# Kernel tuning notes

Measured on AMD Instinct MI355X. Metric: run time of the kernel, lower is better.

Reference implementation:

```python
import functools
import jax, jax.numpy as jnp
from jax import lax
import numpy as np

D_MODEL = 1024
BATCH = 32
SEQ = 256
DEPTH = 4
DEC_BATCH = 8
DEC_SEQ = 2048
PAST_LEN = 512

GRID_W = 64
HEAD_DIM = 64
NA_HEADS = 8
NA_WIN_R = 8
NA_WIN_C = 16
GQA_HEADS = 8
GQA_KV_HEADS = 2
BRANCH_W = 512
N_BRANCH = 4
CONV_K = 3
POOL_WINDOWS = (2, 4, 8, 16)
POOL_GROUPS = 4
POOL_GW = BRANCH_W // POOL_GROUPS
N_EXPERTS = 16
EXPERT_FF = 1024
EC_CAPACITY = 2
Q_BLOCK = 128
ROPE_THETA = 10000.0
LN_EPS = 1e-6
RMS_EPS = 1e-6
N_MOD = 6
ADA_INIT = 0.5
DEEPNORM_ALPHA = (2 * DEPTH) ** 0.25
DEEPNORM_BETA = (8 * DEPTH) ** -0.25
NA_W = NA_HEADS * HEAD_DIM
GQA_QW = GQA_HEADS * HEAD_DIM
GQA_KW = GQA_KV_HEADS * HEAD_DIM
IN_SIZES = (NA_W, NA_W, NA_W, GQA_QW, GQA_KW, GQA_KW, BRANCH_W, BRANCH_W, BRANCH_W, BRANCH_W, N_BRANCH * D_MODEL)
IN_OFFSETS = tuple(int(v) for v in np.cumsum(IN_SIZES)[:-1])
IN_W = int(sum(IN_SIZES))


def layer_norm(x, g, b):
    xf = x.astype(jnp.float32)
    mu = jnp.mean(xf, -1, keepdims=True)
    var = jnp.mean(jnp.square(xf - mu), -1, keepdims=True)
    return ((xf - mu) * lax.rsqrt(var + LN_EPS) * g + b).astype(x.dtype)


def rms_norm(x, g):
    xf = x.astype(jnp.float32)
    return (xf * lax.rsqrt(jnp.mean(xf * xf, -1, keepdims=True) + RMS_EPS) * g).astype(x.dtype)


def adaln(cvec, w, b):
    return jnp.einsum("bd,dk->bk", jax.nn.silu(cvec), w) + b


def modulate(x, shift, scale):
    return x * (1 + scale) + shift


def _rotate(xh, ang):
    x1, x2 = jnp.split(xh.astype(jnp.float32), 2, axis=-1)
    cos = jnp.cos(ang)[None, :, None, :]
    sin = jnp.sin(ang)[None, :, None, :]
    return jnp.concatenate([x1 * cos - x2 * sin, x1 * sin + x2 * cos], -1)


def axial_rope(x):
    L = x.shape[1]
    t = jnp.arange(L)
    n_freq = HEAD_DIM // 4
    inv = ROPE_THETA ** (-jnp.arange(n_freq, dtype=jnp.float32) / n_freq)
    ang_r = (t // GRID_W).astype(jnp.float32)[:, None] * inv
    ang_c = (t % GRID_W).astype(jnp.float32)[:, None] * inv
    xr, xc = jnp.split(x, 2, axis=-1)
    return jnp.concatenate([_rotate(xr, ang_r), _rotate(xc, ang_c)], -1).astype(x.dtype)


def blocked_attention(q, k, v):
    B, Lq, H, dh = q.shape
    G = k.shape[2]
    R = H // G
    scale = dh ** -0.5
    nb = Lq // Q_BLOCK
    qb = q.reshape(B, nb, Q_BLOCK, G, R, dh).transpose(1, 0, 2, 3, 4, 5)

    def one_block(qi):
        s = jnp.einsum("bqgrd,bkgd->bgrqk", qi, k, preferred_element_type=jnp.float32) * scale
        p = jax.nn.softmax(s, axis=-1).astype(v.dtype)
        return jnp.einsum("bgrqk,bkgd->bqgrd", p, v)

    o = lax.map(one_block, qb)
    return o.transpose(1, 0, 2, 3, 4, 5).reshape(B, Lq, H * dh)


def neighbourhood_attention(q, k, v, kc, vc, rpb):
    B, L, H, dh = q.shape
    rows = L // GRID_W
    wr = min(NA_WIN_R, rows)
    wc = NA_WIN_C
    scale = dh ** -0.5
    qg = q.reshape(B, rows, GRID_W, H, dh).transpose(1, 0, 2, 3, 4)
    kg = k.reshape(B, rows, GRID_W, H, dh)
    vg = v.reshape(B, rows, GRID_W, H, dh)
    cols = np.arange(GRID_W)
    col_start = np.clip(cols - wc // 2, 0, GRID_W - wc)
    col_idx = col_start[:, None] + np.arange(wc)[None, :]
    col_rel = col_idx - cols[:, None] + (NA_WIN_C - 1)
    row_starts = jnp.asarray(np.clip(np.arange(rows) - wr // 2, 0, rows - wr), jnp.int32)
    row_ids = jnp.arange(rows, dtype=jnp.int32)

    def one_row(args):
        qr, r, rs = args
        k_rows = lax.dynamic_slice_in_dim(kg, rs, wr, axis=1)
        v_rows = lax.dynamic_slice_in_dim(vg, rs, wr, axis=1)
        k_win = k_rows[:, :, col_idx]
        v_win = v_rows[:, :, col_idx]
        row_rel = rs + jnp.arange(wr) - r + (NA_WIN_R - 1)
        bias = rpb[:, row_rel[:, None, None], col_rel[None, :, :]]
        s_loc = jnp.einsum("bqhd,biqjhd->bhqij", qr, k_win, preferred_element_type=jnp.float32) * scale
        s_loc = s_loc + bias.transpose(0, 2, 1, 3)[None]
        s_ctx = jnp.einsum("bqhd,bphd->bhqp", qr, kc, preferred_element_type=jnp.float32) * scale
        s = jnp.concatenate([s_loc.reshape(B, H, GRID_W, wr * wc), s_ctx], axis=-1)
        p = jax.nn.softmax(s, axis=-1).astype(v.dtype)
        p_loc = p[..., : wr * wc].reshape(B, H, GRID_W, wr, wc)
        p_ctx = p[..., wr * wc:]
        return (jnp.einsum("bhqij,biqjhd->bqhd", p_loc, v_win)
                + jnp.einsum("bhqp,bphd->bqhd", p_ctx, vc))

    o = lax.map(one_row, (qg, row_ids, row_starts))
    return o.transpose(1, 0, 2, 3, 4).reshape(B, L, H * dh)


def short_conv(xb, xc, xh, w, b):
    u = xc * xh
    y = lax.conv_general_dilated(u, w[:, None, :], window_strides=(1,),
                                 padding=[(CONV_K // 2, CONV_K // 2)],
                                 dimension_numbers=("NWC", "WIO", "NWC"),
                                 feature_group_count=BRANCH_W) + b
    return xb * y


def multiscale_pool(u, w_grp, scale):
    B, L, _ = u.shape
    uf = u.astype(jnp.float32)
    cs = jnp.concatenate([jnp.zeros((B, 1, BRANCH_W), jnp.float32), jnp.cumsum(uf, axis=1)], axis=1)
    t = jnp.arange(L)
    outs = []
    for g, win in enumerate(POOL_WINDOWS):
        lo = jnp.clip(t - win // 2, 0, L)
        hi = jnp.clip(t + win // 2, 0, L)
        sl = slice(g * POOL_GW, (g + 1) * POOL_GW)
        csg = cs[..., sl]
        cnt = (hi - lo).astype(jnp.float32)[None, :, None]
        outs.append((csg[:, hi] - csg[:, lo]) / cnt - uf[..., sl])
    pooled = jnp.stack(outs, axis=2).astype(u.dtype)
    mixed = jnp.einsum("blgc,gcd->blgd", pooled, w_grp)
    return mixed.reshape(B, L, BRANCH_W) * scale


def merge_branches(branches, gate_logits, w_branch, w_out):
    B, L, _ = gate_logits.shape
    bstack = jnp.stack(branches, axis=2)
    proj = jnp.einsum("blnc,ncd->blnd", bstack, w_branch)
    gates = jax.nn.sigmoid(gate_logits.reshape(B, L, N_BRANCH, D_MODEL))
    merged = jnp.sum(gates * proj, axis=2)
    return jnp.einsum("bld,de->ble", merged, w_out)


def split_inputs(h, w_in):
    return jnp.split(jnp.einsum("bld,dk->blk", h, w_in), IN_OFFSETS, axis=-1)


def mixer_context(h, p):
    B, L, _ = h.shape
    (na_q, na_k, na_v, g_q, g_k, g_v, cv_b, cv_c, cv_h, pl_u, gate_logits) = split_inputs(h, p["w_in"])
    na_q = na_q.reshape(B, L, NA_HEADS, HEAD_DIM)
    na_k = na_k.reshape(B, L, NA_HEADS, HEAD_DIM)
    na_v = na_v.reshape(B, L, NA_HEADS, HEAD_DIM)
    o_na = blocked_attention(na_q, na_k, na_v)
    g_q = rms_norm(g_q.reshape(B, L, GQA_HEADS, HEAD_DIM), p["qn_g"])
    g_k = rms_norm(g_k.reshape(B, L, GQA_KV_HEADS, HEAD_DIM), p["kn_g"])
    g_v = g_v.reshape(B, L, GQA_KV_HEADS, HEAD_DIM)
    o_gqa = blocked_attention(g_q, g_k, g_v)
    o_conv = short_conv(cv_b, cv_c, cv_h, p["conv_w"], p["conv_b"])
    o_pool = multiscale_pool(pl_u, p["pool_w"], p["pool_scale"])
    y = merge_branches((o_na, o_gqa, o_conv, o_pool), gate_logits, p["w_branch"], p["w_out"])
    return y, (na_k, na_v, g_k, g_v)


def mixer_latent(h, p, na_kc, na_vc, gqa_kc, gqa_vc):
    B, L, _ = h.shape
    (na_q, na_k, na_v, g_q, g_k, g_v, cv_b, cv_c, cv_h, pl_u, gate_logits) = split_inputs(h, p["w_in"])
    o_na = neighbourhood_attention(na_q.reshape(B, L, NA_HEADS, HEAD_DIM),
                                   na_k.reshape(B, L, NA_HEADS, HEAD_DIM),
                                   na_v.reshape(B, L, NA_HEADS, HEAD_DIM),
                                   na_kc, na_vc, p["na_rpb"])
    g_q = axial_rope(rms_norm(g_q.reshape(B, L, GQA_HEADS, HEAD_DIM), p["qn_g"]))
    g_k = axial_rope(rms_norm(g_k.reshape(B, L, GQA_KV_HEADS, HEAD_DIM), p["kn_g"]))
    g_v = g_v.reshape(B, L, GQA_KV_HEADS, HEAD_DIM)
    o_gqa = blocked_attention(g_q, jnp.concatenate([g_k, gqa_kc], axis=1),
                              jnp.concatenate([g_v, gqa_vc], axis=1))
    o_conv = short_conv(cv_b, cv_c, cv_h, p["conv_w"], p["conv_b"])
    o_pool = multiscale_pool(pl_u, p["pool_w"], p["pool_scale"])
    y = merge_branches((o_na, o_gqa, o_conv, o_pool), gate_logits, p["w_branch"], p["w_out"])
    return y, None


def expert_choice_moe(x, w_router, w_gate, w_up, w_down):
    B, L, D = x.shape
    n = B * L
    cap = EC_CAPACITY * n // N_EXPERTS
    xt = x.reshape(n, D)
    aff = jax.nn.softmax(jnp.einsum("nd,de->ne", xt, w_router, preferred_element_type=jnp.float32), axis=-1)
    g, idx = lax.top_k(aff.T, cap)
    xs = xt[idx]
    hdn = jax.nn.silu(jnp.einsum("ecd,edf->ecf", xs, w_gate)) * jnp.einsum("ecd,edf->ecf", xs, w_up)
    ye = jnp.einsum("ecf,efd->ecd", hdn, w_down) * g[..., None].astype(x.dtype)
    y = jnp.zeros_like(xt).at[idx.reshape(-1)].add(ye.reshape(-1, D))
    return y.reshape(B, L, D)


def post_norm_layer(x, mod, mix_fn, p):
    shift1, scale1, gate1, shift2, scale2, gate2 = jnp.split(mod, N_MOD, axis=-1)
    y_mix, ctx = mix_fn(modulate(x, shift1, scale1))
    x = layer_norm(DEEPNORM_ALPHA * x + gate1 * y_mix, p["ln1_g"], p["ln1_b"])
    y_ff = expert_choice_moe(modulate(x, shift2, scale2), p["w_router"], p["w_gate"], p["w_up"], p["w_down"])
    x = layer_norm(DEEPNORM_ALPHA * x + gate2 * y_ff, p["ln2_g"], p["ln2_b"])
    return x, ctx


def setup_inputs(seed: int = 0) -> dict:
    key = jax.random.key(seed)
    ks = jax.random.split(key, 32)
    nrm = lambda k, s: jax.random.normal(k, s, jnp.float32)
    D = D_MODEL
    return {
        "x_prompt": nrm(ks[0], (BATCH, SEQ, D)),
        "x_sample": nrm(ks[1], (DEC_BATCH, DEC_SEQ, D)),
        "cache_na_k": nrm(ks[2], (DEC_BATCH, DEPTH, PAST_LEN, NA_HEADS, HEAD_DIM)),
        "cache_na_v": nrm(ks[3], (DEC_BATCH, DEPTH, PAST_LEN, NA_HEADS, HEAD_DIM)),
        "cache_gqa_k": nrm(ks[4], (DEC_BATCH, DEPTH, PAST_LEN, GQA_KV_HEADS, HEAD_DIM)),
        "cache_gqa_v": nrm(ks[5], (DEC_BATCH, DEPTH, PAST_LEN, GQA_KV_HEADS, HEAD_DIM)),
        "c": nrm(ks[6], (DEC_BATCH, D)),
# ... rest of the reference not shown
```

## Files before the change

### kernel.hip

```cpp
#include <hip/hip_runtime.h>
#include <cstdio>
#include <cstdint>

#ifndef MK_ONE_LAUNCH
#define MK_ONE_LAUNCH 1
#endif

#define LAS __attribute__((address_space(3)))
typedef unsigned short bf16_t;
typedef short bf16x8 __attribute__((ext_vector_type(8)));
typedef float f32x4 __attribute__((ext_vector_type(4)));
typedef float f32x16 __attribute__((ext_vector_type(16)));
typedef unsigned u32x4 __attribute__((ext_vector_type(4)));
typedef unsigned u32x2 __attribute__((ext_vector_type(2)));

constexpr int D = 1024, NCTX = 8192, NLAT = 16384, NTOK = 24576, DEPTH = 4, INW = 8448;
constexpr int C_NAQ = 0, C_NAK = 512, C_NAV = 1024, C_GQ = 1536, C_GK = 2048, C_GV = 2176, C_CVB = 2304, C_CVC = 2816, C_CVH = 3328, C_PLU = 3840, C_GATE = 4352;
constexpr int BRW = 2048;
constexpr float ALPHA = 1.6817928305074290f;
constexpr float LOG2E = 1.4426950408889634f;
constexpr float C2 = 0.125f * 1.4426950408889634f;
constexpr size_t O_X = 0, O_SNAK = (size_t)NTOK * D, O_SNAV = O_SNAK + 16777216, O_SGK = O_SNAV + 16777216, O_SGV = O_SGK + 4194304, O_END = O_SGV + 4194304;
constexpr size_t MiB = 1u << 20;
constexpr size_t WS_CTL = 0, CTL_BYTES = 1 * MiB;
// ... 478 lines not shown
    bf16_t* op = u.o + (size_t)(wid * 32 + r32) * u.opitch + 4 * hh;
#pragma unroll
    for (int g = 0; g < 4; ++g) {
        u32x2 w; w.x = cvt_pk_bf16(o0[4 * g] * inv, o0[4 * g + 1] * inv); w.y = cvt_pk_bf16(o0[4 * g + 2] * inv, o0[4 * g + 3] * inv); *(u32x2*)(op + 8 * g) = w;
        u32x2 x; x.x = cvt_pk_bf16(o1[4 * g] * inv, o1[4 * g + 1] * inv); x.y = cvt_pk_bf16(o1[4 * g + 2] * inv, o1[4 * g + 3] * inv); *(u32x2*)(op + 32 + 8 * g) = x;
    }
#undef ATT_LOAD
#undef ATT_WRITE
#undef ATT_SYNC
#undef ATT_COMPUTE
}

template <int VAR> __device__ __forceinline__ void ph_attention(const Args& a, int l, LAS unsigned char* lds, int G, int bx) {
    const bf16_t* BIG = (const bf16_t*)(a.ws + WS_BIG); bf16_t* BR = VAR ? (bf16_t*)(a.ws + WS_H) : (bf16_t*)(a.ws + WS_BR); const int BRW_ = VAR ? 1024 : BRW;
    for (int i = 0;; ++i) {
        const int au = i * G + bx; if (au >= 1536) break;
        AUnit u; u.k1 = nullptr; u.v1 = nullptr; u.pitch1 = 0; u.nt1 = 0; u.na = 0; u.qrow0 = 0; u.krow0 = 0; u.rpb = nullptr; u.pitch0 = INW;
        if (au < 512) {
            const int b = au >> 6, h = (au >> 3) & 7, qb = au & 7; const size_t rq = (size_t)NCTX + b * 2048 + qb * 256, rk = (size_t)NCTX + b * 2048;
            u.q = BIG + rq * INW + C_GQ + h * 64; u.o = BR + rq * BRW_ + 512 + h * 64;
            u.k0 = BIG + rk * INW + C_GK + (h >> 2) * 64; u.v0 = BIG + rk * INW + C_GV + (h >> 2) * 64; u.nt0 = 32;
            const size_t co = (size_t)((b * 4 + l) * 512) * 128 + (h >> 2) * 64;
            u.k1 = (const bf16_t*)(a.ws + WS_CGK) + co; u.v1 = (const bf16_t*)(a.ws + WS_CGV) + co; u.pitch1 = 128; u.nt1 = 8;
        } else if (au < 1024) {
            const int a2 = au - 512, b = a2 >> 6, h = (a2 >> 3) & 7, rq4 = a2 & 7; const size_t rq = (size_t)NCTX + b * 2048 + rq4 * 256;
            u.q = BIG + rq * INW + C_NAQ + h * 64; u.o = BR + rq * BRW_ + h * 64;
            u.qrow0 = 4 * rq4; u.krow0 = min(max(4 * rq4 - 4, 0), 24); const int kend = min(max(4 * rq4 - 1, 0), 24) + 8; u.nt0 = kend - u.krow0;
            const size_t rk = (size_t)NCTX + b * 2048 + u.krow0 * 64;
            u.k0 = BIG + rk * INW + C_NAK + h * 64; u.v0 = BIG + rk * INW + C_NAV + h * 64;
            const size_t co = (size_t)((b * 4 + l) * 512) * 512 + h * 64;
            u.k1 = (const bf16_t*)(a.ws + WS_CNAK) + co; u.v1 = (const bf16_t*)(a.ws + WS_CNAV) + co; u.pitch1 = 512; u.nt1 = 8;
            u.na = 1; u.rpb = a.in[I_RPB] + (size_t)(l * 8 + h) * 465;
        } else {
            const int a3 = au - 1024, kind = a3 >> 8, b = (a3 & 255) >> 3, h = a3 & 7; const size_t rq = (size_t)b * 256;
            if (kind == 0) { u.q = BIG + rq * INW + C_NAQ + h * 64; u.k0 = BIG + rq * INW + C_NAK + h * 64; u.v0 = BIG + rq * INW + C_NAV + h * 64; u.o = BR + rq * BRW_ + h * 64; }
            else { u.q = BIG + rq * INW + C_GQ + h * 64; u.k0 = BIG + rq * INW + C_GK + (h >> 2) * 64; u.v0 = BIG + rq * INW + C_GV + (h >> 2) * 64; u.o = BR + rq * BRW_ + 512 + h * 64; }
            u.nt0 = 4;
        }
        u.opitch = BRW_; if (u.na) attn_unit<VAR, true>(lds, u); else attn_unit<VAR, false>(lds, u);
    }
}

__device__ __forceinline__ void transpose_item(const float* W, int K, int N, void* WT, int mode, LAS float* scr, int item, int lane, bool fp8 = false, int ncols = 0) {
    const int nblk = (ncols ? ncols : N) >> 5, kb = item / nblk, nb = item - kb * nblk, k0 = kb << 6, n0 = nb << 5;
#pragma unroll 8
    for (int i = 0; i < 32; ++i) { const int kk = 2 * i + (lane >> 5); scr[kk * 33 + (lane & 31)] = W[(size_t)(k0 + kk) * N + n0 + (lane & 31)]; }
    LDS_WAIT();
    const int c = lane & 7;
#pragma unroll
    for (int j = 0; j < 4; ++j) { const int n = (lane >> 3) + 8 * j, nn = n0 + n; const int orow = mode == 0 ? nn : (((nn >> 7) << 8) + (nn & 127) + (mode == 2 ? 128 : 0));
        const LAS float* s = scr + (8 * c) * 33 + n;
        if (fp8) { u32x2 o; o.x = cvt4_fp8(s[0 * 33] * W8_SCALE, s[1 * 33] * W8_SCALE, s[2 * 33] * W8_SCALE, s[3 * 33] * W8_SCALE); o.y = cvt4_fp8(s[4 * 33] * W8_SCALE, s[5 * 33] * W8_SCALE, s[6 * 33] * W8_SCALE, s[7 * 33] * W8_SCALE);
            *(u32x2*)((unsigned char*)WT + (size_t)orow * K + k0 + 8 * c) = o; }
        else { u32x4 o; o.x = cvt_pk_bf16(s[0 * 33], s[1 * 33]); o.y = cvt_pk_bf16(s[2 * 33], s[3 * 33]); o.z = cvt_pk_bf16(s[4 * 33], s[5 * 33]); o.w = cvt_pk_bf16(s[6 * 33], s[7 * 33]);
            *(u32x4*)((bf16_t*)WT + (size_t)orow * K + k0 + 8 * c) = o; } }
    LDS_WAIT();
}
constexpr int NI_WINB = 16 * 136, NI_WIN8 = 16 * 128, NI_WIN = NI_WINB + NI_WIN8, NI_BR = 3 * 256, NI_WO = 512, NI_E = 16 * 512, LAYER_ITEMS = NI_WIN + NI_BR + NI_WO + 3 * NI_E;
constexpr int NT_ITEMS = DEPTH * LAYER_ITEMS, NF_ITEMS = 1024, NC_ITEMS = 40960, P0_ITEMS = NT_ITEMS + NF_ITEMS + NC_ITEMS;

__device__ __forceinline__ void ph_prologue(const Args& a, LAS unsigned char* lds, int G, int bx, int tid, int wave, int lane) {
    { const int gt = bx * 512 + tid;
      if (gt < 1024) { const int pos = gt >> 4, f = gt & 15; const double invd = exp10(-(double)f * 0.25);
          const float ang = (float)pos * (float)invd; const double x = (double)ang;
          const double k = rint(x * 0.15915494309189535); const double r = fma(-k, 6.283185307179586, x) - k * 2.4492935982947064e-16;
          const double r2 = r * r; double ts = r, ss = r, tc = 1.0, sc = 1.0;
          for (int q = 1; q <= 14; ++q) { ts *= -r2 / (double)((2 * q) * (2 * q + 1)); ss += ts; tc *= -r2 / (double)((2 * q - 1) * (2 * q)); sc += tc; }
          float* rt = (float*)(a.ws + WS_ROPE); rt[2 * gt] = (float)sc; rt[2 * gt + 1] = (float)ss; } }
    if (bx < 384) {
        LAS float* sil = (LAS float*)lds; LAS float* part = (LAS float*)(lds + 36864);
        for (int i = tid; i < 9 * 1024; i += 512) { const int r = i >> 10, d = i & 1023; const float cv = r == 0 ? a.in[I_CCTX][d] : a.in[I_C][(r - 1) * 1024 + d]; sil[i] = cv * sigmoidf_(cv); }
        __syncthreads();
        for (int it = bx; it < 384; it += G) { const int l = it / 96, cg = it - l * 96;
            float acc[9];
#pragma unroll
            for (int r = 0; r < 9; ++r) acc[r] = 0.f;
            const float* wp = a.in[I_WADA] + ((size_t)l * 1024 + wave * 128) * 6144 + cg * 64 + lane;
#pragma unroll 8
            for (int d = 0; d < 128; ++d) { const float wv = wp[(size_t)d * 6144];
#pragma unroll
                for (int r = 0; r < 9; ++r) acc[r] += sil[r * 1024 + wave * 128 + d] * wv; }
#pragma unroll
            for (int r = 0; r < 9; ++r) part[(wave * 9 + r) * 64 + lane] = acc[r];
            __syncthreads();
            for (int i = tid; i < 576; i += 512) { const int r = i >> 6, col = i & 63; float s = a.in[I_BADA][l * 6144 + cg * 64 + col];
#pragma unroll
                for (int w = 0; w < 8; ++w) s += part[(w * 9 + r) * 64 + col];
                ((float*)(a.ws + WS_MOD))[(size_t)(l * 9 + r) * 6144 + cg * 64 + col] = s; }
            __syncthreads();
        }
    }
    __syncthreads();
    LAS float* scr = (LAS float*)(lds + wave * 16384);
    const int gw = bx * 8 + wave, NGW = G * 8;
    for (int it = gw; it < P0_ITEMS; it += NGW) {
        if (it < NT_ITEMS) {
            const int l = it / LAYER_ITEMS; int r = it - l * LAYER_ITEMS;
            if (r < NI_WINB) { transpose_item(a.in[I_WIN] + (size_t)l * 1024 * INW, 1024, INW, (bf16_t*)(a.ws + WS_WI) + (size_t)l * INW * 1024, 0, scr, r, lane, false, C_GATE); continue; } r -= NI_WINB;
            if (r < NI_WIN8) { transpose_item(a.in[I_WIN] + (size_t)l * 1024 * INW + C_GATE, 1024, INW, a.ws + WS_WI8 + (size_t)l * 4096 * 1024, 0, scr, r, lane, true, 4096); continue; } r -= NI_WIN8;
            if (r < NI_BR) { const int n = r >> 8; transpose_item(a.in[I_WBR] + (size_t)(l * 4 + n) * 512 * 1024, 512, 1024, (bf16_t*)(a.ws + WS_WBR) + (size_t)(l * 4 + n) * 1024 * 512, 0, scr, r & 255, lane); continue; } r -= NI_BR;
            if (r < NI_WO) { transpose_item(a.in[I_WOUT] + (size_t)l * 1024 * 1024, 1024, 1024, (bf16_t*)(a.ws + WS_WO) + (size_t)l * 1024 * 1024, 0, scr, r, lane); continue; } r -= NI_WO;
            const int which = r / NI_E; r -= which * NI_E; const int e = r >> 9; r &= 511; const size_t le = (size_t)(l * 16 + e);
            if (which == 0) transpose_item(a.in[I_WG] + le * 1048576, 1024, 1024, a.ws + WS_WGU8 + le * 2097152, 1, scr, r, lane, true);
            else if (which == 1) transpose_item(a.in[I_WU] + le * 1048576, 1024, 1024, a.ws + WS_WGU8 + le * 2097152, 2, scr, r, lane, true);
            else transpose_item(a.in[I_WDN] + le * 1048576, 1024, 1024, a.ws + WS_WD8 + le * 1048576, 0, scr, r, lane, true);
        } else if (it < NT_ITEMS + NF_ITEMS) {
            const int r = it - NT_ITEMS, l = r >> 8, g = (r >> 6) & 3, cb = (r >> 4) & 3, db = r & 15, c0 = cb * 32, d0 = db * 64;
            const float* pw = a.in[I_POOLW] + ((size_t)(l * 4 + g) * 128 + c0) * 128;
#pragma unroll 8
            for (int q = 0; q < 64; ++q) scr[lane + 64 * q] = pw[lane + 64 * q];
            LDS_WAIT();
            float acc[32];
#pragma unroll
            for (int ci = 0; ci < 32; ++ci) acc[ci] = 0.f;
            const float* wb = a.in[I_WBR] + ((size_t)(l * 4 + 3) * 512 + g * 128) * 1024 + d0 + lane; const float* ps = a.in[I_POOLS] + l * 512 + g * 128;
            for (int j = 0; j < 128; ++j) { const float wv = wb[(size_t)j * 1024] * ps[j];
#pragma unroll
                for (int ci = 0; ci < 32; ++ci) acc[ci] += scr[ci * 128 + j] * wv; }
            bf16_t* o = (bf16_t*)(a.ws + WS_WBR) + ((size_t)(l * 4 + 3) * 1024 + d0 + lane) * 512 + g * 128 + c0;
#pragma unroll
            for (int q = 0; q < 4; ++q) { u32x4 w; w.x = cvt_pk_bf16(acc[8 * q], acc[8 * q + 1]); w.y = cvt_pk_bf16(acc[8 * q + 2], acc[8 * q + 3]); w.z = cvt_pk_bf16(acc[8 * q + 4], acc[8 * q + 5]); w.w = cvt_pk_bf16(acc[8 * q + 6], acc[8 * q + 7]);
                *(u32x4*)(o + 8 * q) = w; }
            LDS_WAIT();
        } else {
            int r = it - NT_ITEMS - NF_ITEMS; const float* src; bf16_t* dst;
            if (r < 16384) { src = a.in[I_CNAK]; dst = (bf16_t*)(a.ws + WS_CNAK); }
            else if (r < 32768) { r -= 16384; src = a.in[I_CNAV]; dst = (bf16_t*)(a.ws + WS_CNAV); }
            else if (r < 36864) { r -= 32768; src = a.in[I_CGK]; dst = (bf16_t*)(a.ws + WS_CGK); }
            else { r -= 36864; src = a.in[I_CGV]; dst = (bf16_t*)(a.ws + WS_CGV); }
            const size_t e0 = (size_t)r * 512 + lane * 8; const f32x4 x0 = *(const f32x4*)(src + e0), x1 = *(const f32x4*)(src + e0 + 4);
            u32x4 w; w.x = cvt_pk_bf16(x0[0], x0[1]); w.y = cvt_pk_bf16(x0[2], x0[3]); w.z = cvt_pk_bf16(x1[0], x1[1]); w.w = cvt_pk_bf16(x1[2], x1[3]);
            *(u32x4*)(dst + e0) = w;
        }
    }
}

__device__ __forceinline__ float sum16(float v) { v += __shfl_xor(v, 1); v += __shfl_xor(v, 2); v += __shfl_xor(v, 4); v += __shfl_xor(v, 8); return v; }
__device__ __forceinline__ float sum32(float v) { v = sum16(v); v += __shfl_xor(v, 16); return v; }
__device__ __forceinline__ void ph_x(const Args& a, int l, int gw, int NGW, int lane) {
    const float* mod = (const float*)(a.ws + WS_MOD); bf16_t* H = (bf16_t*)(a.ws + WS_H);
    const int* slot = (const int*)(a.ws + WS_SLOT); const float* aff = (const float*)(a.ws + WS_AFF); const bf16_t* YE = (const bf16_t*)(a.ws + WS_YE);
    const int s = lane & 31, r = lane >> 5;
    for (int t0 = gw * 2; t0 < NTOK; t0 += NGW * 2) {
        const int tok = t0 + r, mr = modrow_of_tok(tok); float* xo = a.out + (size_t)tok * D + 8 * s; bf16_t* xb = (bf16_t*)(a.ws + WS_XB) + (size_t)tok * D + 8 * s; f32x4 x[8];
        if (l == 0) { const float* xi = (tok < NCTX ? a.in[I_XP] + (size_t)tok * D : a.in[I_XS] + (size_t)(tok - NCTX) * D) + 8 * s;
#pragma unroll
            for (int c = 0; c < 4; ++c) { x[2 * c] = *(const f32x4*)(xi + 256 * c); x[2 * c + 1] = *(const f32x4*)(xi + 256 * c + 4); }
        } else {
#pragma unroll
            for (int c = 0; c < 4; ++c) { const u32x4 w = *(const u32x4*)(xb + 256 * c); x[2 * c] = (f32x4){h16lo(w.x), h16hi(w.x), h16lo(w.y), h16hi(w.y)}; x[2 * c + 1] = (f32x4){h16lo(w.z), h16hi(w.z), h16lo(w.w), h16hi(w.w)}; }
            f32x4 acc[8];
#pragma unroll
            for (int j = 0; j < 8; ++j) acc[j] = (f32x4){0.f, 0.f, 0.f, 0.f};
            int sl = -1; float af = 0.f; if (s < 16) { sl = slot[tok * 16 + s]; af = aff[tok * 16 + s]; }
            unsigned m = (unsigned)(__ballot(sl >= 0) >> (32 * r)) & 0xffffu;
            const int ebase = tok < NCTX ? 0 : 16384, ecap = tok < NCTX ? 1024 : 2048;
            while (__any(m != 0u)) {
                const bool valid = m != 0u; const int e = valid ? __builtin_ctz(m) : 0; m &= m - 1u;
                const int si = __shfl(sl, (lane & 32) + e); const float g = valid ? __shfl(af, (lane & 32) + e) : 0.f;
                const bf16_t* yr = YE + (size_t)(ebase + e * ecap + (valid ? si : 0)) * D + 8 * s;
#pragma unroll
                for (int c = 0; c < 4; ++c) { const u32x4 w = *(const u32x4*)(yr + 256 * c);
                    acc[2 * c][0] += g * bflo(w.x); acc[2 * c][1] += g * bfhi(w.x); acc[2 * c][2] += g * bflo(w.y); acc[2 * c][3] += g * bfhi(w.y);
                    acc[2 * c + 1][0] += g * bflo(w.z); acc[2 * c + 1][1] += g * bfhi(w.z); acc[2 * c + 1][2] += g * bflo(w.w); acc[2 * c + 1][3] += g * bfhi(w.w); }
            }
            const float* mp = mod + (size_t)((l - 1) * 9 + mr) * 6144 + 5 * 1024 + 8 * s; float s1 = 0.f;
#pragma unroll
            for (int c = 0; c < 4; ++c)
#pragma unroll
                for (int h = 0; h < 2; ++h) { const int j = 2 * c + h; const f32x4 g2 = *(const f32x4*)(mp + 256 * c + 4 * h); x[j] = ALPHA * x[j] + g2 * acc[j]; s1 += (x[j][0] + x[j][1]) + (x[j][2] + x[j][3]); }
            const float mean = sum32(s1) * (1.f / D); float s2 = 0.f;
#pragma unroll
            for (int j = 0; j < 8; ++j) { x[j] = x[j] - mean; s2 += (x[j][0] * x[j][0] + x[j][1] * x[j][1]) + (x[j][2] * x[j][2] + x[j][3] * x[j][3]); }
            const float rstd = 1.0f / sqrtf(sum32(s2) * (1.f / D) + 1e-6f);
            const float* gp = a.in[I_LN2G] + (l - 1) * 1024 + 8 * s; const float* bp = a.in[I_LN2B] + (l - 1) * 1024 + 8 * s;
#pragma unroll
            for (int c = 0; c < 4; ++c)
#pragma unroll
                for (int h = 0; h < 2; ++h) { const int j = 2 * c + h; x[j] = x[j] * rstd * *(const f32x4*)(gp + 256 * c + 4 * h) + *(const f32x4*)(bp + 256 * c + 4 * h); }
        }
        if (l == DEPTH) {
#pragma unroll
            for (int c = 0; c < 4; ++c) { *(f32x4*)(xo + 256 * c) = x[2 * c]; *(f32x4*)(xo + 256 * c + 4) = x[2 * c + 1]; } }
        else {
#pragma unroll
            for (int c = 0; c < 4; ++c) { u32x4 w; w.x = cvt_pk_f16(x[2 * c][0], x[2 * c][1]); w.y = cvt_pk_f16(x[2 * c][2], x[2 * c][3]); w.z = cvt_pk_f16(x[2 * c + 1][0], x[2 * c + 1][1]); w.w = cvt_pk_f16(x[2 * c + 1][2], x[2 * c + 1][3]); *(u32x4*)(xb + 256 * c) = w; } }
        if (l < DEPTH) { const float* mp = mod + (size_t)(l * 9 + mr) * 6144 + 8 * s; bf16_t* ho = H + (size_t)tok * D + 8 * s; unsigned char* ho8 = a.ws + WS_H8 + (size_t)tok * D + 8 * s;
#pragma unroll
            for (int c = 0; c < 4; ++c) { f32x4 h0, h1;
                { const f32x4 sh = *(const f32x4*)(mp + 256 * c), sc = *(const f32x4*)(mp + 1024 + 256 * c); h0 = x[2 * c] * (1.0f + sc) + sh; }
                { const f32x4 sh = *(const f32x4*)(mp + 256 * c + 4), sc = *(const f32x4*)(mp + 1024 + 256 * c + 4); h1 = x[2 * c + 1] * (1.0f + sc) + sh; }
                u32x4 w; w.x = cvt_pk_bf16(h0[0], h0[1]); w.y = cvt_pk_bf16(h0[2], h0[3]); w.z = cvt_pk_bf16(h1[0], h1[1]); w.w = cvt_pk_bf16(h1[2], h1[3]); *(u32x4*)(ho + 256 * c) = w;
                u32x2 w8; w8.x = cvt4_fp8(h0[0], h0[1], h0[2], h0[3]); w8.y = cvt4_fp8(h1[0], h1[1], h1[2], h1[3]); *(u32x2*)(ho8 + 256 * c) = w8; } }
    }
}

__device__ __forceinline__ void ph_thin(const Args& a, int l, int gw, int NGW, int lane) {
    bf16_t* BIG = (bf16_t*)(a.ws + WS_BIG); bf16_t* BR = (bf16_t*)(a.ws + WS_BR); const float* rope = (const float*)(a.ws + WS_ROPE);
    const int sub = lane & 7, quarter = sub >> 1, c0 = 8 * lane;
    for (int q = gw; q < NTOK / 4; q += NGW) {
        const int tok0 = 4 * q; const bool lat = tok0 >= NCTX; const int t0 = lat ? ((tok0 - NCTX) & 2047) : (tok0 & 255), L = lat ? 2048 : 256;
        bf16_t* row0 = BIG + (size_t)tok0 * INW;
#pragma unroll
        for (int pass = 0; pass < 2; ++pass) {
            if (pass == 1 && lane >= 16) break;
            const float* gp = (pass == 0 ? a.in[I_QNG] : a.in[I_KNG]) + l * 64 + 8 * sub; float gw8[8];
#pragma unroll
            for (int i = 0; i < 8; ++i) gw8[i] = gp[i];
            u32x4 w[4];
#pragma unroll
            for (int k = 0; k < 4; ++k) w[k] = *(const u32x4*)(row0 + (size_t)k * INW + (pass == 0 ? C_GQ : C_GK) + 8 * lane);
#pragma unroll
            for (int k = 0; k < 4; ++k) { const int t = t0 + k; const int pos = quarter < 2 ? (t >> 6) : (t & 63);
                float x[8] = {bflo(w[k].x), bfhi(w[k].x), bflo(w[k].y), bfhi(w[k].y), bflo(w[k].z), bfhi(w[k].z), bflo(w[k].w), bfhi(w[k].w)};
                float ss = 0.f;
#pragma unroll
                for (int i = 0; i < 8; ++i) ss += x[i] * x[i];
                ss += __shfl_xor(ss, 1); ss += __shfl_xor(ss, 2); ss += __shfl_xor(ss, 4);
                const float rn = 1.0f / sqrtf(ss * (1.f / 64.f) + 1e-6f);
#pragma unroll
                for (int i = 0; i < 8; ++i) x[i] = x[i] * rn * gw8[i];
                if (lat) { const float* rp = rope + (pos * 16 + (sub & 1) * 8) * 2;
#pragma unroll
                    for (int i = 0; i < 8; ++i) { const float pr = __shfl_xor(x[i], 2); const float cs = rp[2 * i], sn = rp[2 * i + 1];
                        x[i] = (quarter & 1) ? (pr * sn + x[i] * cs) : (x[i] * cs - pr * sn); } }
                u32x4 o; o.x = cvt_pk_bf16(x[0], x[1]); o.y = cvt_pk_bf16(x[2], x[3]); o.z = cvt_pk_bf16(x[4], x[5]); o.w = cvt_pk_bf16(x[6], x[7]);
                *(u32x4*)(row0 + (size_t)k * INW + (pass == 0 ? C_GQ : C_GK) + 8 * lane) = o;
                if (pass == 1 && !lat) { float* so = a.out + O_SGK + ((size_t)((tok0 >> 8) * 4 + l) * 256 + t) * 128 + 8 * lane; *(f32x4*)so = (f32x4){x[0], x[1], x[2], x[3]}; *(f32x4*)(so + 4) = (f32x4){x[4], x[5], x[6], x[7]}; } }
        }
        { float u[6][8];
#pragma unroll
          for (int rr = 0; rr < 6; ++rr) { const int tt = t0 - 1 + rr;
              if (tt >= 0 && tt < L) { const bf16_t* p = row0 + (ptrdiff_t)(rr - 1) * INW; const u32x4 cw = *(const u32x4*)(p + C_CVC + c0), hw = *(const u32x4*)(p + C_CVH + c0);
                  u[rr][0] = bflo(cw.x) * bflo(hw.x); u[rr][1] = bfhi(cw.x) * bfhi(hw.x); u[rr][2] = bflo(cw.y) * bflo(hw.y); u[rr][3] = bfhi(cw.y) * bfhi(hw.y);
                  u[rr][4] = bflo(cw.z) * bflo(hw.z); u[rr][5] = bfhi(cw.z) * bfhi(hw.z); u[rr][6] = bflo(cw.w) * bflo(hw.w); u[rr][7] = bfhi(cw.w) * bfhi(hw.w); }
              else {
#pragma unroll
                  for (int i = 0; i < 8; ++i) u[rr][i] = 0.f; } }
          const float* cb = a.in[I_CONVB] + l * 512 + c0; const float* wk = a.in[I_CONVW] + (size_t)l * 3 * 512 + c0; float w0[8], w1[8], w2[8], bb[8];
#pragma unroll
          for (int i = 0; i < 8; ++i) { w0[i] = wk[i]; w1[i] = wk[512 + i]; w2[i] = wk[1024 + i]; bb[i] = cb[i]; }
#pragma unroll
          for (int k = 0; k < 4; ++k) { const u32x4 bw = *(const u32x4*)(row0 + (size_t)k * INW + C_CVB + c0); float y[8];
#pragma unroll
              for (int i = 0; i < 8; ++i) y[i] = bb[i] + w0[i] * u[k][i] + w1[i] * u[k + 1][i] + w2[i] * u[k + 2][i];
              u32x4 o; o.x = cvt_pk_bf16(bflo(bw.x) * y[0], bfhi(bw.x) * y[1]); o.y = cvt_pk_bf16(bflo(bw.y) * y[2], bfhi(bw.y) * y[3]); o.z = cvt_pk_bf16(bflo(bw.z) * y[4], bfhi(bw.z) * y[5]); o.w = cvt_pk_bf16(bflo(bw.w) * y[6], bfhi(bw.w) * y[7]);
              *(u32x4*)(BR + (size_t)(tok0 + k) * BRW + 1024 + c0) = o; } }
        { const int half = 1 << (lane >> 4); float sm[4][8], own[4][8];
#pragma unroll
          for (int k = 0; k < 4; ++k)
#pragma unroll
              for (int i = 0; i < 8; ++i) { sm[k][i] = 0.f; own[k][i] = 0.f; }
          for (int rr = t0 - half; rr < t0 + 3 + half; ++rr) { if (rr < 0 || rr >= L) continue;
              const u32x4 w = *(const u32x4*)(row0 + (ptrdiff_t)(rr - t0) * INW + C_PLU + c0);
              const float v[8] = {bflo(w.x), bfhi(w.x), bflo(w.y), bfhi(w.y), bflo(w.z), bfhi(w.z), bflo(w.w), bfhi(w.w)};
#pragma unroll
              for (int k = 0; k < 4; ++k) { const bool in = rr >= t0 + k - half && rr < t0 + k + half; const bool me = rr == t0 + k;
#pragma unroll
                  for (int i = 0; i < 8; ++i) { sm[k][i] += in ? v[i] : 0.f; own[k][i] = me ? v[i] : own[k][i]; } } }
#pragma unroll
          for (int k = 0; k < 4; ++k) { const int t = t0 + k; const float ic = 1.0f / (float)(min(t + half, L) - max(t - half, 0));
              u32x4 o; o.x = cvt_pk_bf16(sm[k][0] * ic - own[k][0], sm[k][1] * ic - own[k][1]); o.y = cvt_pk_bf16(sm[k][2] * ic - own[k][2], sm[k][3] * ic - own[k][3]);
              o.z = cvt_pk_bf16(sm[k][4] * ic - own[k][4], sm[k][5] * ic - own[k][5]); o.w = cvt_pk_bf16(sm[k][6] * ic - own[k][6], sm[k][7] * ic - own[k][7]);
              *(u32x4*)(BR + (size_t)(tok0 + k) * BRW + 1536 + c0) = o; } }
    }
}

__device__ __forceinline__ void ph_ln1(const Args& a, int l, LAS unsigned char* lds, int tid, int gw, int NGW, int lane) {
    LAS float* wrT = (LAS float*)lds;
    { const float* src = a.in[I_WR] + (size_t)l * 1024 * 16; for (int i = tid; i < 16384; i += 512) wrT[(i & 15) * 1024 + (i >> 4)] = src[i]; }
    __syncthreads();
    const float* mod = (const float*)(a.ws + WS_MOD); const bf16_t* V = (const bf16_t*)(a.ws + WS_V); unsigned char* H8 = a.ws + WS_H8;
    float* aff = (float*)(a.ws + WS_AFF); float* afft = (float*)(a.ws + WS_AFFT);
    const int s = lane & 15, r = lane >> 4;
    const float* gp = a.in[I_LN1G] + l * 1024 + 8 * s; const float* bp = a.in[I_LN1B] + l * 1024 + 8 * s;
    for (int t0 = gw * 4; t0 < NTOK; t0 += NGW * 4) {
        const int tok = t0 + r; const float* mp = mod + (size_t)(l * 9 + modrow_of_tok(tok)) * 6144 + 8 * s; const bf16_t* vr = V + (size_t)tok * D + 8 * s;
        bf16_t* xo = (bf16_t*)(a.ws + WS_XB) + (size_t)tok * D + 8 * s; unsigned char* ho = H8 + (size_t)tok * D + 8 * s;
        f32x4 v[16]; float s1 = 0.f;
#pragma unroll
        for (int c = 0; c < 8; ++c) { const u32x4 w = *(const u32x4*)(vr + 128 * c); v[2 * c] = (f32x4){h16lo(w.x), h16hi(w.x), h16lo(w.y), h16hi(w.y)}; v[2 * c + 1] = (f32x4){h16lo(w.z), h16hi(w.z), h16lo(w.w), h16hi(w.w)}; }
#pragma unroll
        for (int j = 0; j < 16; ++j) s1 += (v[j][0] + v[j][1]) + (v[j][2] + v[j][3]);
        const float mean = sum16(s1) * (1.f / D); float s2 = 0.f;
#pragma unroll
        for (int j = 0; j < 16; ++j) { v[j] = v[j] - mean; s2 += (v[j][0] * v[j][0] + v[j][1] * v[j][1]) + (v[j][2] * v[j][2] + v[j][3] * v[j][3]); }
        const float rstd = 1.0f / sqrtf(sum16(s2) * (1.f / D) + 1e-6f);
        float p[16];
#pragma unroll
        for (int e = 0; e < 16; ++e) p[e] = 0.f;
#pragma unroll
        for (int c = 0; c < 8; ++c) { f32x4 hh[2], xx[2];
#pragma unroll
            for (int h = 0; h < 2; ++h) { const int o = 128 * c + 4 * h; const f32x4 x1 = v[2 * c + h] * rstd * *(const f32x4*)(gp + o) + *(const f32x4*)(bp + o); xx[h] = x1;
                hh[h] = x1 * (1.0f + *(const f32x4*)(mp + 4 * 1024 + o)) + *(const f32x4*)(mp + 3 * 1024 + o); }
            { u32x4 w; w.x = cvt_pk_f16(xx[0][0], xx[0][1]); w.y = cvt_pk_f16(xx[0][2], xx[0][3]); w.z = cvt_pk_f16(xx[1][0], xx[1][1]); w.w = cvt_pk_f16(xx[1][2], xx[1][3]); *(u32x4*)(xo + 128 * c) = w; }
            { u32x2 w; w.x = cvt4_fp8(hh[0][0], hh[0][1], hh[0][2], hh[0][3]); w.y = cvt4_fp8(hh[1][0], hh[1][1], hh[1][2], hh[1][3]); *(u32x2*)(ho + 128 * c) = w; }
#pragma unroll
            for (int e = 0; e < 16; ++e) { const f32x4 w0 = *(const LAS f32x4*)(wrT + e * 1024 + 128 * c + 8 * s), w1 = *(const LAS f32x4*)(wrT + e * 1024 + 128 * c + 8 * s + 4);
                p[e] += (hh[0][0] * w0[0] + hh[0][1] * w0[1]) + (hh[0][2] * w0[2] + hh[0][3] * w0[3]) + (hh[1][0] * w1[0] + hh[1][1] * w1[1]) + (hh[1][2] * w1[2] + hh[1][3] * w1[3]); }
            asm volatile("" ::: "memory"); }
        float mx = -1e30f;
#pragma unroll
        for (int e = 0; e < 16; ++e) { p[e] = sum16(p[e]); mx = fmaxf(mx, p[e]); }
        float den = 0.f;
#pragma unroll
        for (int e = 0; e < 16; ++e) { p[e] = expf(p[e] - mx); den += p[e]; }
        float mine = 0.f;
#pragma unroll
        for (int e = 0; e < 16; ++e) mine = (s == e) ? p[e] / den : mine;
        aff[tok * 16 + s] = mine; afft[(size_t)s * NTOK + tok] = mine;
    }
}

__device__ __forceinline__ int block_excl_scan(int v, LAS int* sc, int tid, int& total) {
    const int lane = tid & 63, w = tid >> 6; int inc = v;
#pragma unroll
    for (int o = 1; o < 64; o <<= 1) { const int t = __shfl_up(inc, o); if (lane >= o) inc += t; }
    if (lane == 63) sc[w] = inc;
    __syncthreads();
    int off = 0, tot = 0;
#pragma unroll
    for (int i = 0; i < 8; ++i) { const int s = sc[i]; off += (i < w) ? s : 0; tot += s; }
    __syncthreads();
    total = tot; return off + inc - v;
}
__device__ __forceinline__ void ph_topk(const Args& a, LAS unsigned char* lds, int G, int bx, int tid) {
    LAS unsigned* keys = (LAS unsigned*)lds; LAS unsigned* hist = keys + 16384; LAS int* sc = (LAS int*)(hist + 256); LAS unsigned* bc = (LAS unsigned*)(sc + 16);
    const float* afft = (const float*)(a.ws + WS_AFFT); int* slot = (int*)(a.ws + WS_SLOT); int* idx = (int*)(a.ws + WS_IDX);
    const int lane = tid & 63;
    for (int prob = bx; prob < 32; prob += G) {
        const bool lat = prob >= 16; const int e = prob & 15, n = lat ? NLAT : NCTX, cap = n >> 3, tbase = lat ? NCTX : 0, lbase = lat ? 16384 + e * 2048 : e * 1024;
        for (int i = tid; i < n; i += 512) keys[i] = __float_as_uint(afft[(size_t)e * NTOK + tbase + i]);
        unsigned prefix = 0u, mask = 0u; int krem = cap;
        for (int pass = 3; pass >= 0; --pass) { const int shift = 8 * pass;
            if (tid < 256) hist[tid] = 0u;
            __syncthreads();
            for (int i = tid; i < n; i += 512) { const unsigned k = keys[i]; if ((k & mask) == prefix) atomicAdd((unsigned*)&hist[(k >> shift) & 255u], 1u); }
            __syncthreads();
            if (tid < 64) { unsigned h[4]; unsigned s = 0u;
#pragma unroll
                for (int b = 0; b < 4; ++b) { h[b] = hist[4 * lane + b]; s += h[b]; }
                unsigned suf = s;
#pragma unroll
                for (int o = 1; o < 64; o <<= 1) { const unsigned t = __shfl_down(suf, o); if (lane + o < 64) suf += t; }
                unsigned cum = suf - s;
#pragma unroll
                for (int b = 3; b >= 0; --b) { const unsigned c = h[b]; if (cum < (unsigned)krem && cum + c >= (unsigned)krem) { bc[0] = prefix | ((unsigned)(4 * lane + b) << shift); bc[1] = (unsigned)krem - cum; } cum += c; } }
            __syncthreads();
            prefix = bc[0]; krem = (int)bc[1]; mask |= 255u << shift;
            __syncthreads();
        }
        const unsigned T = prefix; const int C = n >> 9, i0 = tid * C; int ceq = 0;
        for (int i = 0; i < C; ++i) ceq += (keys[i0 + i] == T) ? 1 : 0;
        int tot; int er = block_excl_scan(ceq, sc, tid, tot); int csel = 0; { int e2 = er;
            for (int i = 0; i < C; ++i) { const unsigned k = keys[i0 + i]; const bool sel = k > T || (k == T && e2 < krem); e2 += (k == T) ? 1 : 0; csel += sel ? 1 : 0; } }
        int so = block_excl_scan(csel, sc, tid, tot);
        for (int i = 0; i < C; ++i) { const unsigned k = keys[i0 + i]; const bool sel = k > T || (k == T && er < krem); er += (k == T) ? 1 : 0;
            const int tok = tbase + i0 + i; slot[tok * 16 + e] = sel ? so : -1; if (sel) { idx[lbase + so] = tok; ++so; } }
        __syncthreads();
    }
}

__device__ __forceinline__ Args load_args() {
#if defined(__HIP_DEVICE_COMPILE__)
    const __attribute__((address_space(4))) unsigned char* p = (const __attribute__((address_space(4))) unsigned char*)__builtin_amdgcn_kernarg_segment_ptr(); asm volatile("" : "+s"(p));
    return *(const __attribute__((address_space(4))) Args*)p;
#else
    return Args{};
#endif
}
#define PH_VIEW() const Args a = load_args(); const int tid = opaque_v((int)threadIdx.x), lane = tid & 63, wave = __builtin_amdgcn_readfirstlane(tid >> 6); \
    const int G = opaque_s((int)gridDim.x), bx = opaque_s((int)blockIdx.x), gw = bx * 8 + wave, NGW = G * 8; LAS unsigned char* lds = (LAS unsigned char*)smem; (void)lane; (void)wave; (void)gw; (void)NGW; (void)lds; (void)tid
constexpr int N_PHASES = 2 + 10 * DEPTH;
#ifndef PH_MASK
#define PH_MASK 0xFFFF
#endif
#define PHON(j) (((PH_MASK) >> (j)) & 1)
#ifndef ATT_SHADOW
#define ATT_SHADOW 0
#endif
#ifndef REP_MASK
#define REP_MASK 0
#endif
#define NREP(j) (1 + (((REP_MASK) >> (j)) & 1))
__global__ void __launch_bounds__(512, 2) mk_fwd(Args a_) {
    extern __shared__ __attribute__((aligned(16))) unsigned char smem[];
    { volatile LAS unsigned* MISC = (volatile LAS unsigned*)((LAS unsigned char*)smem + MISC_OFF);
      if (threadIdx.x < 32) MISC[threadIdx.x] = 0u;
      __syncthreads();
      (void)xcd_barrier_post((unsigned*)(a_.ws + WS_CTL) + CW_BAR, MISC + 8); }
    const int lo = a_.ph_lo, hi = a_.ph_hi;
#define IN(k) (lo <= (k) && (k) < hi)
#define SEAM(k) do { if (IN(k) && IN((k) + 1)) { const Args sa = load_args(); XcdBarrier b; b.bar = (unsigned*)(sa.ws + WS_CTL) + CW_BAR; b.x = xb_xcc_id(); b.st = (volatile LAS unsigned*)((LAS unsigned char*)smem + MISC_OFF) + 8; xcd_barrier(b); } } while (0)
#define SEAMF() do { const Args sa = load_args(); XcdBarrier b; b.bar = (unsigned*)(sa.ws + WS_CTL) + CW_BAR; b.x = xb_xcc_id(); b.st = (volatile LAS unsigned*)((LAS unsigned char*)smem + MISC_OFF) + 8; xcd_barrier(b); } while (0)
    if (PHON(10) && IN(0)) for (int rep_ = 0; rep_ < NREP(10); ++rep_) { if (rep_) { SEAMF(); } { PH_VIEW(); ph_prologue(a, lds, G, bx, tid, wave, lane); } }
    SEAM(0);
    for (int l = 0; l < DEPTH; ++l) {
        const int pb = 1 + 10 * l;
        if (PHON(0) && IN(pb + 0)) { PH_VIEW(); ph_x(a, l, gw, NGW, lane); }
        SEAM(pb + 0);
        if (PHON(1) && IN(pb + 1)) for (int rep_ = 0; rep_ < NREP(1); ++rep_) { if (rep_) { SEAMF(); } { PH_VIEW(); { pg8::SchedLin S{G, bx, 96, 17, 1, (const char*)(a.ws + WS_H), (const char*)(a.ws + WS_WI) + (size_t)l * INW * 1024 * 2, 1024, 1024, 0, 0};
              pg8::EpiWin E{(bf16_t*)(a.ws + WS_BIG), a.out, l}; pg8::gemm_phase(lds, 1024, S, E); }
            { pg8::SchedLin S{G, bx, 96, 16, 1, (const char*)(a.ws + WS_H8), (const char*)(a.ws + WS_WI8) + (size_t)l * 4096 * 1024, 512, 512, 0, 0};
              pg8::EpiWinGate E{(bf16_t*)(a.ws + WS_BIG)}; pg8::gemm_phase(lds, 512, S, E); } } }
        SEAM(pb + 1);
        if (PHON(2) && IN(pb + 2)) { PH_VIEW(); ph_thin(a, l, gw, NGW, lane); }
        SEAM(pb + 2);
        if (PHON(3) && IN(pb + 3)) for (int rep_ = 0; rep_ < NREP(3); ++rep_) { if (rep_) { SEAMF(); } { PH_VIEW(); ph_attention<0>(a, l, lds, G, bx); if (ATT_SHADOW) ph_attention<ATT_SHADOW>(a, l, lds, G, bx); } }
        SEAM(pb + 3);
        if (PHON(4) && IN(pb + 4)) for (int rep_ = 0; rep_ < NREP(4); ++rep_) { if (rep_) { SEAMF(); } { PH_VIEW(); pg8::SchedLin S{G, bx, 96, 4, 4, (const char*)(a.ws + WS_BR), (const char*)(a.ws + WS_WBR) + (size_t)l * 4 * 1024 * 512 * 2, BRW, 512, 512 * 2, (size_t)1024 * 512 * 2};
            pg8::EpiBranch E{(const bf16_t*)(a.ws + WS_BIG), (bf16_t*)(a.ws + WS_MRG)}; pg8::gemm_phase(lds, 512, S, E); } }
        SEAM(pb + 4);
        if (PHON(5) && IN(pb + 5)) for (int rep_ = 0; rep_ < NREP(5); ++rep_) { if (rep_) { SEAMF(); } { PH_VIEW(); pg8::SchedLin S{G, bx, 96, 4, 1, (const char*)(a.ws + WS_MRG), (const char*)(a.ws + WS_WO) + (size_t)l * 1024 * 1024 * 2, 1024, 1024, 0, 0};
            pg8::EpiWout E{(const bf16_t*)(a.ws + WS_XB), (const float*)(a.ws + WS_MOD) + (size_t)l * 9 * 6144, (bf16_t*)(a.ws + WS_V)}; pg8::gemm_phase(lds, 1024, S, E); } }
        SEAM(pb + 5);
        if (PHON(6) && IN(pb + 6)) for (int rep_ = 0; rep_ < NREP(6); ++rep_) { if (rep_) { SEAMF(); } { PH_VIEW(); ph_ln1(a, l, lds, tid, gw, NGW, lane); } }
        SEAM(pb + 6);
        if (PHON(7) && IN(pb + 7)) for (int rep_ = 0; rep_ < NREP(7); ++rep_) { if (rep_) { SEAMF(); } { PH_VIEW(); ph_topk(a, lds, G, bx, tid); } }
        SEAM(pb + 7);
        if (PHON(8) && IN(pb + 8)) for (int rep_ = 0; rep_ < NREP(8); ++rep_) { if (rep_) { SEAMF(); } { PH_VIEW(); pg8::SchedGU S{G, bx, (const char*)(a.ws + WS_H8), (const char*)(a.ws + WS_WGU8) + (size_t)l * 16 * 2048 * 1024, (const int*)(a.ws + WS_IDX)};
            pg8::EpiGU E{a.ws + WS_HDN}; pg8::gemm_phase(lds, 512, S, E); } }
        SEAM(pb + 8);
        if (PHON(9) && IN(pb + 9)) for (int rep_ = 0; rep_ < NREP(9); ++rep_) { if (rep_) { SEAMF(); } { PH_VIEW(); pg8::SchedDown S{G, bx, (const char*)(a.ws + WS_HDN), (const char*)(a.ws + WS_WD8) + (size_t)l * 16 * 1024 * 1024};
            pg8::EpiDown E{(bf16_t*)(a.ws + WS_YE)}; pg8::gemm_phase(lds, 512, S, E); } }
        SEAM(pb + 9);
    }
    if (PHON(0) && IN(N_PHASES - 1)) { PH_VIEW(); ph_x(a, DEPTH, gw, NGW, lane); }
#undef IN
#undef SEAM
}

extern "C" void kernel_launch(void* const* d_in, const int* in_sizes, int n_in, void* d_out, int out_size, void* d_ws, size_t ws_size, hipStream_t stream) {
    static int grid = 0;
    if (grid == 0) {
        if (n_in != 28 || (size_t)out_size != O_END || ws_size < WS_END) { fprintf(stderr, "kernel_launch: unexpected problem (n_in %d, out %d, ws %zu); nothing launched\n", n_in, out_size, ws_size); grid = -1; return; }
        int dev = 0, cus = 0, per_cu = 0;
        if (hipGetDevice(&dev) != hipSuccess || hipDeviceGetAttribute(&cus, hipDeviceAttributeMultiprocessorCount, dev) != hipSuccess) { grid = -1; return; }
        if (hipFuncSetAttribute((const void*)mk_fwd, hipFuncAttributeMaxDynamicSharedMemorySize, LDS_BYTES) != hipSuccess) { fprintf(stderr, "kernel_launch: hipFuncSetAttribute failed\n"); grid = -1; return; }
        if (hipOccupancyMaxActiveBlocksPerMultiprocessor(&per_cu, (const void*)mk_fwd, 512, LDS_BYTES) != hipSuccess || per_cu < 1) { fprintf(stderr, "kernel_launch: occupancy query reports %d blocks per CU\n", per_cu); }
        (void)hipGetLastError();
        grid = cus;
    }
    if (grid < 0) return;
    (void)hipMemsetAsync((char*)d_ws + WS_CTL, 0, CTL_BYTES, stream);
    Args a{};
    for (int i = 0; i < 28; ++i) a.in[i] = (const float*)d_in[i];
    a.out = (float*)d_out; a.ws = (unsigned char*)d_ws;
#if MK_ONE_LAUNCH
    a.ph_lo = 0; a.ph_hi = N_PHASES;
    hipLaunchKernelGGL(mk_fwd, dim3(grid), dim3(512), LDS_BYTES, stream, a);
#else
    for (int p = 0; p < N_PHASES; ++p) { a.ph_lo = p; a.ph_hi = p + 1; hipLaunchKernelGGL(mk_fwd, dim3(grid), dim3(512), LDS_BYTES, stream, a); }
#endif
}
```

Before: 5.596 ms.

## Rework expert-choice top-k radix select and transpose slot layout

The top-k selection changes from four 8-bit radix passes to three passes with 12/10/10-bit digits, using a 4096-bin histogram. Keys in LDS are padded every 32 entries to avoid bank conflicts on the strided per-thread scans. The slot table becomes expert-major, staged through LDS and written coalesced instead of with strided per-token stores. The combine phase reads the new layout, trading coalesced reads there for strided 16-way reads, and the prefix-scan step now loops over more bins per lane.

```diff
diff --git a/kernel.hip b/kernel.hip
--- a/kernel.hip
+++ b/kernel.hip
@@ -654,7 +654,7 @@
             f32x4 acc[8];
 #pragma unroll
             for (int j = 0; j < 8; ++j) acc[j] = (f32x4){0.f, 0.f, 0.f, 0.f};
-            int sl = -1; float af = 0.f; if (s < 16) { sl = slot[tok * 16 + s]; af = aff[tok * 16 + s]; }
+            int sl = -1; float af = 0.f; if (s < 16) { sl = slot[(size_t)s * NTOK + tok]; af = aff[tok * 16 + s]; }
             unsigned m = (unsigned)(__ballot(sl >= 0) >> (32 * r)) & 0xffffu;
             const int ebase = tok < NCTX ? 0 : 16384, ecap = tok < NCTX ? 1024 : 2048;
             while (__any(m != 0u)) {
@@ -828,40 +828,44 @@
     total = tot; return off + inc - v;
 }
 __device__ __forceinline__ void ph_topk(const Args& a, LAS unsigned char* lds, int G, int bx, int tid) {
-    LAS unsigned* keys = (LAS unsigned*)lds; LAS unsigned* hist = keys + 16384; LAS int* sc = (LAS int*)(hist + 256); LAS unsigned* bc = (LAS unsigned*)(sc + 16);
+    LAS unsigned* keys = (LAS unsigned*)lds; LAS unsigned* hist = keys + 16384 + 512; LAS int* sc = (LAS int*)(hist + 4096); LAS unsigned* bc = (LAS unsigned*)(sc + 16);
     const float* afft = (const float*)(a.ws + WS_AFFT); int* slot = (int*)(a.ws + WS_SLOT); int* idx = (int*)(a.ws + WS_IDX);
     const int lane = tid & 63;
+#define KIDX(j) ((j) + ((j) >> 5))
     for (int prob = bx; prob < 32; prob += G) {
         const bool lat = prob >= 16; const int e = prob & 15, n = lat ? NLAT : NCTX, cap = n >> 3, tbase = lat ? NCTX : 0, lbase = lat ? 16384 + e * 2048 : e * 1024;
-        for (int i = tid; i < n; i += 512) keys[i] = __float_as_uint(afft[(size_t)e * NTOK + tbase + i]);
+        for (int i = tid; i < n; i += 512) keys[KIDX(i)] = __float_as_uint(afft[(size_t)e * NTOK + tbase + i]);
         unsigned prefix = 0u, mask = 0u; int krem = cap;
-        for (int pass = 3; pass >= 0; --pass) { const int shift = 8 * pass;
-            if (tid < 256) hist[tid] = 0u;
+#pragma unroll 1
+        for (int pass = 0; pass < 3; ++pass) { const int shift = pass == 0 ? 20 : pass == 1 ? 10 : 0, nbin = pass == 0 ? 4096 : 1024;
+            for (int i = tid; i < nbin; i += 512) hist[i] = 0u;
             __syncthreads();
-            for (int i = tid; i < n; i += 512) { const unsigned k = keys[i]; if ((k & mask) == prefix) atomicAdd((unsigned*)&hist[(k >> shift) & 255u], 1u); }
+            for (int i = tid; i < n; i += 512) { const unsigned k = keys[KIDX(i)]; if ((k & mask) == prefix) atomicAdd((unsigned*)&hist[(k >> shift) & (unsigned)(nbin - 1)], 1u); }
             __syncthreads();
-            if (tid < 64) { unsigned h[4]; unsigned s = 0u;
-#pragma unroll
-                for (int b = 0; b < 4; ++b) { h[b] = hist[4 * lane + b]; s += h[b]; }
+            if (tid < 64) { const int per = nbin >> 6; unsigned s = 0u;
+                for (int b = 0; b < per; ++b) s += hist[per * lane + b];
                 unsigned suf = s;
 #pragma unroll
                 for (int o = 1; o < 64; o <<= 1) { const unsigned t = __shfl_down(suf, o); if (lane + o < 64) suf += t; }
                 unsigned cum = suf - s;
-#pragma unroll
-                for (int b = 3; b >= 0; --b) { const unsigned c = h[b]; if (cum < (unsigned)krem && cum + c >= (unsigned)krem) { bc[0] = prefix | ((unsigned)(4 * lane + b) << shift); bc[1] = (unsigned)krem - cum; } cum += c; } }
+                if (cum < (unsigned)krem && cum + s >= (unsigned)krem) {
+                    for (int b = per - 1; b >= 0; --b) { const unsigned c = hist[per * lane + b]; if (cum + c >= (unsigned)krem) { bc[0] = prefix | ((unsigned)(per * lane + b) << shift); bc[1] = (unsigned)krem - cum; break; } cum += c; } } }
             __syncthreads();
-            prefix = bc[0]; krem = (int)bc[1]; mask |= 255u << shift;
+            prefix = bc[0]; krem = (int)bc[1]; mask |= (unsigned)(nbin - 1) << shift;
             __syncthreads();
         }
         const unsigned T = prefix; const int C = n >> 9, i0 = tid * C; int ceq = 0;
-        for (int i = 0; i < C; ++i) ceq += (keys[i0 + i] == T) ? 1 : 0;
+        for (int i = 0; i < C; ++i) ceq += (keys[KIDX(i0 + i)] == T) ? 1 : 0;
         int tot; int er = block_excl_scan(ceq, sc, tid, tot); int csel = 0; { int e2 = er;
-            for (int i = 0; i < C; ++i) { const unsigned k = keys[i0 + i]; const bool sel = k > T || (k == T && e2 < krem); e2 += (k == T) ? 1 : 0; csel += sel ? 1 : 0; } }
+            for (int i = 0; i < C; ++i) { const unsigned k = keys[KIDX(i0 + i)]; const bool sel = k > T || (k == T && e2 < krem); e2 += (k == T) ? 1 : 0; csel += sel ? 1 : 0; } }
         int so = block_excl_scan(csel, sc, tid, tot);
-        for (int i = 0; i < C; ++i) { const unsigned k = keys[i0 + i]; const bool sel = k > T || (k == T && er < krem); er += (k == T) ? 1 : 0;
-            const int tok = tbase + i0 + i; slot[tok * 16 + e] = sel ? so : -1; if (sel) { idx[lbase + so] = tok; ++so; } }
+        for (int i = 0; i < C; ++i) { const unsigned k = keys[KIDX(i0 + i)]; const bool sel = k > T || (k == T && er < krem); er += (k == T) ? 1 : 0;
+            keys[KIDX(i0 + i)] = sel ? (unsigned)so : 0xffffffffu; if (sel) { idx[lbase + so] = tbase + i0 + i; ++so; } }
         __syncthreads();
-    }
+        for (int i = tid; i < n; i += 512) slot[(size_t)e * NTOK + tbase + i] = (int)keys[KIDX(i)];
+        __syncthreads();
+    }
+#undef KIDX
 }
 
 __device__ __forceinline__ Args load_args() {
```

Result: no change. 5.552 ms (-0.8%).
